# Kernel tuning notes

Measured on AMD Instinct MI355X. Metric: run time of the kernel, lower is better.

Reference implementation:

```python
import math
import jax, jax.numpy as jnp
from jax import lax

D_MODEL = 1024
BATCH = 2
SEQ = 8192
DEPTH = 1
DEC_BATCH = 32
DEC_SEQ = 4
PAST_LEN = 8192
PAGE_SIZE = 128

FOX_HEADS = 8
FOX_HEAD_DIM = 64
FOX_WIDTH = FOX_HEADS * FOX_HEAD_DIM
FORGET_BIAS_CENTER = 3.0
Q_BLOCK = 128
GDN_HEADS = 4
GDN_KEY_DIM = 128
GDN_VAL_DIM = 128
GDN_QK_WIDTH = GDN_HEADS * GDN_KEY_DIM
GDN_V_WIDTH = GDN_HEADS * GDN_VAL_DIM
GDN_CONV_WIDTH = 4
GDN_CONV_CH = 2 * GDN_QK_WIDTH + GDN_V_WIDTH
GDN_CHUNK = 64
D_FF = 4 * D_MODEL
PLE_DIM = 256
NORM_EPS = 1e-6
IN_SPLITS = (FOX_WIDTH, FOX_WIDTH, FOX_WIDTH, FOX_HEADS, GDN_CONV_CH, GDN_HEADS, GDN_HEADS, GDN_V_WIDTH, 2 * D_MODEL)
D_IN = 3 * FOX_WIDTH + FOX_HEADS + GDN_CONV_CH + 2 * GDN_HEADS + GDN_V_WIDTH + 2 * D_MODEL


def rmsnorm(x, g):
    xf = x.astype(jnp.float32)
    y = xf * lax.rsqrt(jnp.mean(xf * xf, axis=-1, keepdims=True) + NORM_EPS)
    return (y * g.astype(jnp.float32)).astype(x.dtype)


def l2norm(x):
    xf = x.astype(jnp.float32)
    return xf * lax.rsqrt(jnp.sum(xf * xf, axis=-1, keepdims=True) + NORM_EPS)


def split_columns(proj):
    outs = []
    start = 0
    for width in IN_SPLITS:
        outs.append(proj[..., start:start + width])
        start += width
    return outs


def fox_prompt_attend(q, k, v, logf):
    b, seq_len, h, dh = q.shape
    n_blocks = seq_len // Q_BLOCK
    cum = jnp.cumsum(logf, axis=1).transpose(0, 2, 1)
    q_blocks = jnp.moveaxis(q.reshape(b, n_blocks, Q_BLOCK, h, dh), 1, 0)
    cum_blocks = jnp.moveaxis(cum.reshape(b, h, n_blocks, Q_BLOCK), 2, 0)
    key_pos = jnp.arange(seq_len)
    scale = dh ** -0.5

    def one_block(args):
        blk, q_i, cum_i = args
        s = jnp.einsum('bqhd,bkhd->bhqk', q_i, k).astype(jnp.float32) * scale
        s = s + cum_i[..., :, None] - cum[:, :, None, :]
        q_pos = blk * Q_BLOCK + jnp.arange(Q_BLOCK)
        s = jnp.where(q_pos[:, None] >= key_pos[None, :], s, -jnp.inf)
        p = jax.nn.softmax(s, axis=-1).astype(v.dtype)
        return jnp.einsum('bhqk,bkhd->bqhd', p, v)

    out = lax.map(one_block, (jnp.arange(n_blocks), q_blocks, cum_blocks))
    return jnp.moveaxis(out, 0, 1).reshape(b, seq_len, h, dh)


def fox_sample_attend(q, k, v, logf, k_pool, v_pool, logf_pool, page_table):
    b, s_new, h, dh = q.shape
    n_pages = page_table.shape[1]
    past = n_pages * k_pool.shape[1]
    k_past = k_pool[page_table].reshape(b, past, h, dh)
    v_past = v_pool[page_table].reshape(b, past, h, dh)
    lf_past = logf_pool[page_table].reshape(b, past, h)
    k_all = jnp.concatenate([k_past.astype(k.dtype), k], axis=1)
    v_all = jnp.concatenate([v_past.astype(v.dtype), v], axis=1)
    cum = jnp.cumsum(jnp.concatenate([lf_past.astype(jnp.float32), logf], axis=1), axis=1).transpose(0, 2, 1)
    s = jnp.einsum('bqhd,bkhd->bhqk', q, k_all).astype(jnp.float32) * (dh ** -0.5)
    s = s + cum[:, :, past:, None] - cum[:, :, None, :]
    q_pos = past + jnp.arange(s_new)
    key_pos = jnp.arange(past + s_new)
    s = jnp.where(q_pos[:, None] >= key_pos[None, :], s, -jnp.inf)
    p = jax.nn.softmax(s, axis=-1).astype(v.dtype)
    return jnp.einsum('bhqk,bkhd->bqhd', p, v_all)


def causal_short_conv(x, buf, w):
    seq_len = x.shape[1]
    xp = jnp.concatenate([buf.astype(x.dtype), x], axis=1)
    y = w[0] * xp[:, 0:seq_len]
    for i in range(1, GDN_CONV_WIDTH):
        y = y + w[i] * xp[:, i:i + seq_len]
    return jax.nn.silu(y), xp[:, seq_len:]


def gated_delta_chunked(q, k, v, g, beta, s0):
    b, seq_len, h, dk = q.shape
    dv = v.shape[-1]
    c = math.gcd(seq_len, GDN_CHUNK)
    n = seq_len // c

    def to_chunks(a):
        a = a.reshape((b, n, c, h) + a.shape[3:])
        return jnp.moveaxis(a, 3, 1)

    qc, kc, vc, gc, bc = (to_chunks(a) for a in (q, k, v, g, beta))
    cum = jnp.cumsum(gc, axis=-1)
    idx = jnp.arange(c)
    causal = idx[:, None] >= idx[None, :]
    strict = idx[:, None] > idx[None, :]
    decay = jnp.exp(jnp.where(causal, cum[..., :, None] - cum[..., None, :], -jnp.inf))
    k_beta = kc * bc[..., None]
    amat = jnp.where(strict, jnp.einsum('bhnid,bhnjd->bhnij', k_beta, kc) * decay, 0.0)
    eye = jnp.eye(c, dtype=amat.dtype)
    tmat = lax.linalg.triangular_solve(amat + eye, jnp.broadcast_to(eye, amat.shape), left_side=True, lower=True)
    u = tmat @ (vc * bc[..., None])
    w = tmat @ (k_beta * jnp.exp(cum)[..., None])
    qk = jnp.einsum('bhnid,bhnjd->bhnij', qc, kc) * decay
    q_dec = qc * jnp.exp(cum)[..., None]
    k_dec = kc * jnp.exp(cum[..., -1:] - cum)[..., None]
    chunk_decay = jnp.exp(cum[..., -1])

    def step(state, xs):
        u_n, w_n, qk_n, q_n, k_n, d_n = xs
        v_new = u_n - w_n @ state
        o_n = q_n @ state + qk_n @ v_new
        state = state * d_n[..., None, None] + jnp.einsum('bhck,bhcv->bhkv', k_n, v_new)
        return state, o_n

    xs = tuple(jnp.moveaxis(a, 2, 0) for a in (u, w, qk, q_dec, k_dec, chunk_decay))
    s_final, o = lax.scan(step, s0, xs)
    o = jnp.moveaxis(jnp.moveaxis(o, 0, 2), 1, 3).reshape(b, seq_len, h, dv)
    return o, s_final


def hybrid_layer(x, ple, lw, attend_fn, conv_buf, ssm_state):
    b, seq_len, _ = x.shape
    f32 = jnp.float32
    xn = rmsnorm(x, lw['norm_mix_g'])
    proj = xn @ lw['w_in']
    fq, fk, fv, ff, gqkv, ga, gb, gz, gates = split_columns(proj)
    fq = rmsnorm(fq.reshape(b, seq_len, FOX_HEADS, FOX_HEAD_DIM), lw['fox_q_norm_g'])
    fk = rmsnorm(fk.reshape(b, seq_len, FOX_HEADS, FOX_HEAD_DIM), lw['fox_k_norm_g'])
    fv = fv.reshape(b, seq_len, FOX_HEADS, FOX_HEAD_DIM)
    logf = jax.nn.log_sigmoid((ff + lw['fox_f_bias']).astype(f32))
    o_a = attend_fn(fq, fk, fv, logf).reshape(b, seq_len, FOX_WIDTH)
    conv_out, conv_new = causal_short_conv(gqkv, conv_buf, lw['gdn_conv_w'])
    gq = conv_out[..., :GDN_QK_WIDTH].reshape(b, seq_len, GDN_HEADS, GDN_KEY_DIM)
    gk = conv_out[..., GDN_QK_WIDTH:2 * GDN_QK_WIDTH].reshape(b, seq_len, GDN_HEADS, GDN_KEY_DIM)
    gv = conv_out[..., 2 * GDN_QK_WIDTH:].reshape(b, seq_len, GDN_HEADS, GDN_VAL_DIM).astype(f32)
    gq = l2norm(gq) * (GDN_KEY_DIM ** -0.5)
    gk = l2norm(gk)
    log_decay = -jnp.exp(lw['gdn_a_log'].astype(f32)) * jax.nn.softplus(ga.astype(f32) + lw['gdn_dt_bias'].astype(f32))
    beta = jax.nn.sigmoid(gb.astype(f32))
    o_b, ssm_new = gated_delta_chunked(gq, gk, gv, log_decay, beta, ssm_state.astype(f32))
    o_b = rmsnorm(o_b, lw['gdn_out_norm_g']) * jax.nn.silu(gz.reshape(b, seq_len, GDN_HEADS, GDN_VAL_DIM).astype(f32))
    o_b = o_b.reshape(b, seq_len, GDN_V_WIDTH).astype(x.dtype)
    gate_a, gate_b = jnp.split(jax.nn.sigmoid(gates), 2, axis=-1)
    merged = gate_a * (o_a @ lw['w_branch_a']) + gate_b * (o_b @ lw['w_branch_b'])
    x = x + merged @ lw['w_out']
    h = rmsnorm(x, lw['norm_mlp_g'])
    x = x + jnp.square(jax.nn.relu(h @ lw['w_up'])) @ lw['w_down']
    ple_gate = jax.nn.sigmoid(rmsnorm(x, lw['norm_ple_g']) @ lw['w_ple_gate'])
    x = x + ple_gate * (ple @ lw['w_ple'])
    return x, (fk, fv, logf, conv_new, ssm_new)


def setup_inputs(seed: int = 0) -> dict:
    key = jax.random.key(seed)
    ks = jax.random.split(key, 32)
    f32 = jnp.float32
    n_pages = PAST_LEN // PAGE_SIZE
    n_used = DEC_BATCH * n_pages
    n_pool = n_used + (n_used + 3) // 4

    def nrm(k, shape, scale):
        return jax.random.normal(k, shape, f32) * scale

    dt = jnp.exp(jax.random.uniform(ks[16], (DEPTH, GDN_HEADS), f32, math.log(1e-3), math.log(1e-1)))
    return {
        'x_prompt': nrm(ks[0], (BATCH, SEQ, D_MODEL), 1.0),
        'x_sample': nrm(ks[1], (DEC_BATCH, DEC_SEQ, D_MODEL), 1.0),
        'p_prompt': nrm(ks[2], (DEPTH, BATCH, SEQ, PLE_DIM), 1.0),
        'p_sample': nrm(ks[3], (DEPTH, DEC_BATCH, DEC_SEQ, PLE_DIM), 1.0),
        'cache_k': nrm(ks[4], (DEPTH, n_pool, PAGE_SIZE, FOX_HEADS, FOX_HEAD_DIM), 1.0),
        'cache_v': nrm(ks[5], (DEPTH, n_pool, PAGE_SIZE, FOX_HEADS, FOX_HEAD_DIM), 1.0),
        'cache_logf': jax.nn.log_sigmoid(FORGET_BIAS_CENTER + nrm(ks[6], (DEPTH, n_pool, PAGE_SIZE, FOX_HEADS), 1.0)),
        'state_conv': nrm(ks[7], (DEPTH, DEC_BATCH, GDN_CONV_WIDTH - 1, GDN_CONV_CH), 1.0),
        'state_ssm': nrm(ks[8], (DEPTH, DEC_BATCH, GDN_HEADS, GDN_KEY_DIM, GDN_VAL_DIM), 0.3),
        'page_table': jax.random.permutation(ks[9], n_pool)[:n_used].reshape(DEC_BATCH, n_pages).astype(jnp.int32),
        'norm_mix_g': 1.0 + nrm(ks[10], (DEPTH, D_MODEL), 0.02),
        'w_in': nrm(ks[11], (DEPTH, D_MODEL, D_IN), D_MODEL ** -0.5),
        'fox_f_bias': FORGET_BIAS_CENTER + nrm(ks[12], (DEPTH, FOX_HEADS), 0.5),
        'fox_q_norm_g': 1.0 + nrm(ks[13], (DEPTH, FOX_HEAD_DIM), 0.02),
        'fox_k_norm_g': 1.0 + nrm(ks[14], (DEPTH, FOX_HEAD_DIM), 0.02),
        'gdn_conv_w': nrm(ks[15], (DEPTH, GDN_CONV_WIDTH, GDN_CONV_CH), GDN_CONV_WIDTH ** -0.5),
        'gdn_a_log': jnp.log(jax.random.uniform(ks[17], (DEPTH, GDN_HEADS), f32, 1.0, 16.0)),
        'gdn_dt_bias': dt + jnp.log(-jnp.expm1(-dt)),
        'gdn_out_norm_g': 1.0 + nrm(ks[18], (DEPTH, GDN_VAL_DIM), 0.02),
        'w_branch_a': nrm(ks[19], (DEPTH, FOX_WIDTH, D_MODEL), FOX_WIDTH ** -0.5),
        'w_branch_b': nrm(ks[20], (DEPTH, GDN_V_WIDTH, D_MODEL), GDN_V_WIDTH ** -0.5),
        'w_out': nrm(ks[21], (DEPTH, D_MODEL, D_MODEL), D_MODEL ** -0.5),
        'norm_mlp_g': 1.0 + nrm(ks[22], (DEPTH, D_MODEL), 0.02),
        'w_up': nrm(ks[23], (DEPTH, D_MODEL, D_FF), D_MODEL ** -0.5),
        'w_down': nrm(ks[24], (DEPTH, D_FF, D_MODEL), D_FF ** -0.5),
        'norm_ple_g': 1.0 + nrm(ks[25], (DEPTH, D_MODEL), 0.02),
        'w_ple_gate': nrm(ks[26], (DEPTH, D_MODEL, D_MODEL), D_MODEL ** -0.5),
        'w_ple': nrm(ks[27], (DEPTH, PLE_DIM, D_MODEL), PLE_DIM ** -0.5),
    }


def reference(x_prompt, x_sample, p_prompt, p_sample, cache_k, cache_v, cache_logf, state_conv, state_ssm, page_table,
              norm_mix_g, w_in, fox_f_bias, fox_q_norm_g, fox_k_norm_g, gdn_conv_w, gdn_a_log, gdn_dt_bias,
              gdn_out_norm_g, w_branch_a, w_branch_b, w_out, norm_mlp_g, w_up, w_down, norm_ple_g, w_ple_gate, w_ple):
    y_prompt = x_prompt
    y_sample = x_sample
# ... rest of the reference not shown
```

## Files before the change

### kernel.hip

```cpp
#include <hip/hip_runtime.h>
#include <cstdio>
#include <cstdint>
#include <cmath>

constexpr int D = 1024, SEQ = 8192, NB = 2, MP = NB * SEQ;
constexpr int DB = 32, DS = 4, MS = DB * DS;
constexpr int MT = MP + MS, MPAD = 16640;
constexpr int FH = 8, FD = 64, FW = 512;
constexpr int GH = 4, GK = 128, GV = 128, CCH = 1536, CW = 4;
constexpr int DFF = 4096, PLE = 256, DIN = 5648;
constexpr int PAST = 8192, PAGE = 128, NPAGES = 64;
constexpr int NIN = 5888;
constexpr float EPS = 1e-6f;
constexpr float C2 = 0.125f * 1.4426950408889634f;
constexpr float LOG2E = 1.4426950408889634f;

constexpr size_t OFF_YP = 0, OFF_YS = 16777216, OFF_KP = 16908288, OFF_VP = 25296896, OFF_LFP = 33685504, OFF_CVP = 33816576,
                 OFF_SSP = 33825792, OFF_KS = 33956864, OFF_VS = 34022400, OFF_LFS = 34087936, OFF_CVS = 34088960, OFF_SSS = 34236416, OUT_TOTAL = 36333568;

constexpr size_t MiB = 1u << 20;
constexpr size_t WS_CTL = 0, CTL_ZERO_BYTES = 1 * MiB;
constexpr size_t WS_WIN = 2 * MiB, WS_WAB = 14 * MiB, WS_WOUT = 16 * MiB, WS_WUP = 18 * MiB, WS_WDN = 26 * MiB, WS_WGT = 34 * MiB, WS_WPL = 36 * MiB;
constexpr size_t WS_XN = 40 * MiB, WS_QB = 74 * MiB, WS_KB = 91 * MiB, WS_VB = 108 * MiB, WS_GQ = 126 * MiB, WS_GZ = 176 * MiB, WS_GT = 194 * MiB;
constexpr size_t WS_GAB = 260 * MiB, WS_LGF = 261 * MiB, WS_CUM = 262 * MiB, WS_OAB = 264 * MiB, WS_MRG = 298 * MiB, WS_X1 = 332 * MiB, WS_X1B = 398 * MiB;
// ... 46 lines not shown
typedef unsigned short bf16_t;
typedef short bf16x8 __attribute__((ext_vector_type(8)));
typedef float f32x4 __attribute__((ext_vector_type(4)));
typedef unsigned u32x4 __attribute__((ext_vector_type(4)));
constexpr int BM = 256, BK = 64, HALF = 128, HTB = HALF * BK * 2  , STAGE_BYTES = 8 * HTB, NXCD = 8, WGM = 8;

__host__ __device__ __forceinline__ int lds_byte(int r, int c) { const int st = (r >> 4) * 2 + (c >> 5), rr = r & 15, cc = c & 31, ob = rr * 64 + cc * 2; return st * 1024 + (ob ^ (((ob >> 9) & 1) << 5)); }
__host__ __device__ __forceinline__ void stage_rc(int b, int& R, int& C) { const int st = b / 1024, sb = b % 1024, swz = sb ^ (((sb >> 9) & 1) << 5); R = (st >> 1) * 16 + swz / 64; C = (st & 1) * 32 + (swz % 64) / 2; }
__host__ __device__ __forceinline__ int perm32(int rho) { const int n = rho >> 4, i = rho & 15; return 8 * (i >> 2) + 4 * n + (i & 3); }

struct Unit { int pm, pn; };
struct Gemm { const bf16_t* A; const bf16_t* Bt; int M, N, K; };

struct StaticOrder {
    int nM, nN, nwg, G, c;
    __host__ __device__ void init(int M, int N, int G_, int c_) { nM = M / BM; nN = N / BM; nwg = nM * nN; G = G_; c = c_; }
    __host__ __device__ bool next(int i, Unit& u) const {
        const long L = (long)i * G + c; if (L >= nwg) return false;
        int wgid = (int)L; { const int q = nwg / NXCD, r = nwg % NXCD, xcd = wgid % NXCD, off = wgid / NXCD; wgid = (xcd < r ? xcd * (q + 1) : r * (q + 1) + (xcd - r) * q) + off; }
        const int nig = WGM * nN, gid = wgid / nig, fm = gid * WGM, gsz = (nM - fm) < WGM ? (nM - fm) : WGM;
        u.pm = fm + ((wgid % nig) % gsz); u.pn = (wgid % nig) / gsz; return true;
    }
    __device__ __forceinline__ void prefetch(int) const {}
    __device__ __forceinline__ void a_ready(const Unit&) const {}
    __device__ __forceinline__ void done(const Unit&) const {}
};
struct QueueOrder {
    unsigned* head; volatile PG8_LAS unsigned* slot; int nM, nN, nwg;
    __device__ __forceinline__ void init(int M, int N, unsigned* h, volatile PG8_LAS unsigned* s) { nM = M / BM; nN = N / BM; nwg = nM * nN; head = h; slot = s; }
    __device__ __forceinline__ void prefetch(int i) const { if (threadIdx.x == 0) slot[i & 1] = __hip_atomic_fetch_add(head, 1u, __ATOMIC_RELAXED, __HIP_MEMORY_SCOPE_AGENT); }
    __device__ __forceinline__ bool next(int i, Unit& u) const {
        if (i == 0) { __syncthreads(); prefetch(0); __syncthreads(); }
        const int idx = (int)slot[i & 1]; if (idx >= nwg) return false;
        const int nig = WGM * nN, gid = idx / nig, fm = gid * WGM, gsz = (nM - fm) < WGM ? (nM - fm) : WGM;
        u.pm = fm + ((idx % nig) % gsz); u.pn = (idx % nig) / gsz; return true;
    }
    __device__ __forceinline__ void a_ready(const Unit&) const {}
    __device__ __forceinline__ void done(const Unit&) const {}
};

__device__ __forceinline__ unsigned cvt_pk_bf16(float lo, float hi) { unsigned r; asm volatile("v_cvt_pk_bf16_f32 %0, %1, %2" : "=v"(r) : "v"(lo), "v"(hi)); return r; }
#define EPI_GEOM int t_ = threadIdx.x; asm volatile("" : "+v"(t_)); const int wid_ = t_ >> 6, wr = wid_ >> 2, wc = wid_ & 3, fr = t_ & 15, fq = (t_ & 63) >> 4;
__device__ __forceinline__ u32x4 pack8(const f32x4 v0, const f32x4 v1) { u32x4 w; w.x = cvt_pk_bf16(v0[0], v0[1]); w.y = cvt_pk_bf16(v0[2], v0[3]); w.z = cvt_pk_bf16(v1[0], v1[1]); w.w = cvt_pk_bf16(v1[2], v1[3]); return w; }
__device__ __forceinline__ float* out_row(float* out, size_t offp, size_t offs, int row, int width) {
    if (row < MP) return out + offp + (size_t)row * width;
    if (row < MT) return out + offs + (size_t)(row - MP) * width;
    return nullptr;
}
struct EpiIn {
    static constexpr bool PERM = true, AFTER_DRAIN = false, MIDK = false;
    bf16_t *QB, *KB, *VB, *GQ, *GZ, *GT; float *GAB, *LGF; float* out;
    const PG8_LAS float* par;
    __device__ __forceinline__ void operator()(const f32x4 (&acc)[2][2][4][2], const Unit& u, int, int, int, int) const {
        EPI_GEOM
        const int pn = u.pn; const int row0 = u.pm * BM + wr * 64 + fr;
// ... 255 lines not shown
#pragma unroll
                for (int n = 0; n < 2; ++n) acc[a][b][m][n] = (f32x4){0.f, 0.f, 0.f, 0.f};
    bf16x8 At[4][2], B0[2][2], B1[2][2];
    const char* cA = (const char*)g.A + (size_t)cur.pm * tstep; const char* cB = (const char*)g.Bt + (size_t)cur.pn * tstep;
    S.a_ready(cur);
    if constexpr (SP2) {
        PG8_STAGE(PG8_SB(0, 0), cB, voffB); PG8_STAGE(PG8_SB(0, 1), cB + hstep, voffB); PG8_STAGE(PG8_SA(0, 0), cA, voffA); PG8_STAGE(PG8_SA(0, 1), cA + hstep, voffA);
        if (wr == 1) PG8_BAR;
        PG8_WAIT_V(2); PG8_BAR;
        PG8_STAGE(PG8_SB(1, 0), cB + kstep, voffB); PG8_STAGE(PG8_SA(1, 0), cA + kstep, voffA); PG8_STAGE(PG8_SB(1, 1), cB + hstep + kstep, voffB);
        PG8_WAIT_V(6); PG8_BAR;
    } else {
        PG8_STAGE(PG8_SB(0, 0), cB, voffB); PG8_STAGE(PG8_SA(0, 0), cA, voffA); PG8_STAGE(PG8_SB(0, 1), cB + hstep, voffB); PG8_STAGE(PG8_SA(0, 1), cA + hstep, voffA);
        if (wr == 1) PG8_BAR;
        PG8_WAIT_V(4); PG8_BAR;
        PG8_STAGE(PG8_SB(1, 0), cB + kstep, voffB); PG8_STAGE(PG8_SA(1, 0), cA + kstep, voffA); PG8_STAGE(PG8_SB(1, 1), cB + hstep + kstep, voffB);
        PG8_WAIT_V(6); PG8_BAR;
    }
    for (;;) {
        S.prefetch(ui + 1);
        bool has_next = false; const char* nA = cA; const char* nB = cB;
#pragma unroll 1
        for (int t = 0; t < nt; t += 2) {
            if constexpr (Epi::MIDK) { if (t == (nt >> 1)) E.mid(acc, cur, wr, wc, fr, fq); }
            const bool last = (t == nt - 2);
            if (last) { has_next = S.next(ui + 1, nxt); if (has_next) { nA = (const char*)g.A + (size_t)nxt.pm * tstep; nB = (const char*)g.Bt + (size_t)nxt.pn * tstep; } }
            const char* a1 = cA + (size_t)(t + 1) * kstep;
            const char* a2 = last ? nA : cA + (size_t)(t + 2) * kstep; const char* b2 = last ? nB : cB + (size_t)(t + 2) * kstep;
            const char* a3 = a2 + kstep; const char* b3 = b2 + kstep;
            if (last && has_next) S.a_ready(nxt);
            if constexpr (SP2) {
            PG8_LDB(B0, 0, 0); PG8_LDB(B1, 0, 1); PG8_SCHED; PG8_LDA(At, 0, 0); PG8_STAGE(PG8_SA(1, 1), a1 + hstep, voffA);
            PG8_WAIT_V(8); PG8_WAIT_L(0); PG8_BAR; PG8_MMA(0, 0, At, B0); PG8_MMA(0, 1, At, B1); PG8_BAR; PG8_SCHED;
            PG8_LDA(At, 0, 1); PG8_STAGE(PG8_SB(0, 0), b2, voffB); PG8_STAGE(PG8_SB(0, 1), b2 + hstep, voffB); PG8_STAGE(PG8_SA(0, 0), a2, voffA);
            PG8_WAIT_V(8); PG8_WAIT_L(0); PG8_BAR; PG8_MMA(1, 0, At, B0); PG8_MMA(1, 1, At, B1); PG8_BAR; PG8_SCHED;
            PG8_LDB(B0, 1, 0); PG8_LDB(B1, 1, 1); PG8_SCHED; PG8_LDA(At, 1, 0); PG8_STAGE(PG8_SA(0, 1), a2 + hstep, voffA);
            PG8_WAIT_V(8); PG8_WAIT_L(0); PG8_BAR; PG8_MMA(0, 0, At, B0); PG8_MMA(0, 1, At, B1); PG8_BAR; PG8_SCHED;
            PG8_LDA(At, 1, 1); PG8_STAGE(PG8_SB(1, 0), b3, voffB); PG8_STAGE(PG8_SB(1, 1), b3 + hstep, voffB); PG8_STAGE(PG8_SA(1, 0), a3, voffA);
            PG8_WAIT_V(8); PG8_WAIT_L(0); PG8_BAR; PG8_MMA(1, 0, At, B0); PG8_MMA(1, 1, At, B1); PG8_BAR; PG8_SCHED;
            } else {
            PG8_LDB(B0, 0, 0); PG8_SCHED; PG8_LDA(At, 0, 0); PG8_STAGE(PG8_SA(1, 1), a1 + hstep, voffA);
            PG8_WAIT_L(8); PG8_BAR; PG8_WAIT_L(0); PG8_MMA(0, 0, At, B0); PG8_BAR; PG8_SCHED;
            PG8_LDB(B1, 0, 1); PG8_STAGE(PG8_SB(0, 0), b2, voffB);
            PG8_BAR; PG8_WAIT_L(0); PG8_MMA(0, 1, At, B1); PG8_BAR;
            PG8_LDA(At, 0, 1); PG8_STAGE(PG8_SA(0, 0), a2, voffA);
            PG8_BAR; PG8_WAIT_L(0); PG8_MMA(1, 0, At, B0); PG8_BAR; PG8_SCHED;
// ... 765 lines not shown
    for (int i = 0; i < 32; ++i) so[(size_t)i * 128] = S[i];
    {
        float ssj[4];
#pragma unroll
        for (int j = 0; j < 4; ++j) { const float v = wave_sum(ov[j] * ov[j]); if (F.lane == 0) red[j * 8 + F.wave] = v; }
        __syncthreads();
#pragma unroll
        for (int j = 0; j < 4; ++j) ssj[j] = red[j * 8] + red[j * 8 + 1];
        if (rg == 0) {
            const bf16* GZ = (const bf16*)(F.ws + WS_GZ); bf16* OAB = (bf16*)(F.ws + WS_OAB); const float gn = F.in[18][dv];
#pragma unroll
            for (int j = 0; j < 4; ++j) { const size_t row = MP + s * 4 + j; const float y = ov[j] * __builtin_amdgcn_rsqf(ssj[j] * (1.0f / 128.0f) + EPS) * gn * bf2f(GZ[row * 512 + h * 128 + dv]);
                OAB[row * D + 512 + h * 128 + dv] = (bf16)f2bf(y); }
        }
    }
    __syncthreads();
}
__device__ __forceinline__ void fox_cumsum_seg(Frame& F, int w) {
    int tid_o = threadIdx.x; asm volatile("" : "+v"(tid_o));
    const int b = w >> 7, seg = w & 127, i = tid_o >> 3, h = tid_o & 7;
    LAS float* part = (LAS float*)(F.lds + RING_OFF);
    const float* src = (const float*)(F.ws + WS_LGF) + (size_t)b * SEQ * 8;
    __syncthreads();
    float a = 0.f;
    { float a0 = 0.f, a1 = 0.f, a2 = 0.f, a3 = 0.f; int sgi = 0;
      for (; sgi + 8 <= seg; sgi += 8) { float v[8];
#pragma unroll
          for (int q = 0; q < 8; ++q) v[q] = src[(size_t)(64 * (sgi + q) + i) * 8 + h];
          a0 += v[0] + v[4]; a1 += v[1] + v[5]; a2 += v[2] + v[6]; a3 += v[3] + v[7]; }
      for (; sgi < seg; ++sgi) a0 += src[(size_t)(64 * sgi + i) * 8 + h];
      a = (a0 + a1) + (a2 + a3); }
    const float mine = src[(size_t)(64 * seg + i) * 8 + h];
    part[i * 8 + h] = a; part[512 + i * 8 + h] = mine;
    __syncthreads();
    float run = 0.f;
#pragma unroll 8
    for (int q = 0; q < 64; ++q) run += part[q * 8 + h];
    for (int q = 0; q <= i; ++q) run += part[512 + q * 8 + h];
    ((float*)(F.ws + WS_CUM))[((size_t)b * SEQ + 64 * seg + i) * 8 + h] = run * LOG2E;
    __syncthreads();
}
__device__ __forceinline__ void conv_out_job(Frame& F) {
    const bf16* GQ = (const bf16*)(F.ws + WS_GQ);
    for (int e = F.vcu * (NWAVES * 64) + F.tid; e < (NB * 3 + DB * 3) * CCH; e += F.G * NWAVES * 64) {
        const int rr = e / CCH, c = e % CCH;
        if (rr < NB * 3) { const int b = rr / 3, i = rr % 3; F.out[OFF_CVP + (size_t)rr * CCH + c] = bf2f(GQ[((size_t)b * SEQ + SEQ - 3 + i) * CCH + c]); }
        else { const int r2 = rr - NB * 3, s = r2 / 3, i = r2 % 3; F.out[OFF_CVS + (size_t)r2 * CCH + c] = bf2f(GQ[(size_t)(MP + s * 4 + 1 + i) * CCH + c]); }
    }
}
__device__ __forceinline__ void gdn_outnorm_rows(Frame& F) {
    const float* OG = (const float*)(F.ws + WS_OG); const bf16* GZ = (const bf16*)(F.ws + WS_GZ); bf16* OAB = (bf16*)(F.ws + WS_OAB);
    const int gw = F.vcu * NWAVES + F.wave, NGW = F.G * NWAVES, lane = F.lane;
    const f32x4 g0 = *(const f32x4*)(F.in[18] + (lane & 15) * 8), g1 = *(const f32x4*)(F.in[18] + (lane & 15) * 8 + 4);
    for (int m0 = gw; m0 < MP; m0 += 4 * NGW) {
        f32x4 a[4], c[4]; v4u z[4];
#pragma unroll
        for (int k = 0; k < 4; ++k) { const size_t m = (size_t)m0 + (size_t)k * NGW; a[k] = *(const f32x4*)(OG + m * 512 + lane * 8); c[k] = *(const f32x4*)(OG + m * 512 + lane * 8 + 4); z[k] = *(const v4u*)(GZ + m * 512 + lane * 8); }
#pragma unroll
        for (int k = 0; k < 4; ++k) { const size_t m = (size_t)m0 + (size_t)k * NGW;
            float ss = (a[k][0] * a[k][0] + a[k][1] * a[k][1]) + (a[k][2] * a[k][2] + a[k][3] * a[k][3]) + (c[k][0] * c[k][0] + c[k][1] * c[k][1]) + (c[k][2] * c[k][2] + c[k][3] * c[k][3]);
            ss = red16(ss);
            const float rs = __builtin_amdgcn_rsqf(ss * (1.0f / 128.0f) + EPS);
            v4u o; o.x = pk2(a[k][0] * rs * g0[0] * bflo(z[k].x), a[k][1] * rs * g0[1] * bfhi(z[k].x)); o.y = pk2(a[k][2] * rs * g0[2] * bflo(z[k].y), a[k][3] * rs * g0[3] * bfhi(z[k].y));
            o.z = pk2(c[k][0] * rs * g1[0] * bflo(z[k].z), c[k][1] * rs * g1[1] * bfhi(z[k].z)); o.w = pk2(c[k][2] * rs * g1[2] * bflo(z[k].w), c[k][3] * rs * g1[3] * bfhi(z[k].w));
            *(v4u*)(OAB + m * D + 512 + lane * 8) = o; }
    }
}
template <bool AF32, bool SUMSQ>
__device__ __forceinline__ void skinny_tile(const void* A, int lda, const bf16* Bt, int ldb, int n0, int k0, int k1, int wave, int lane, f32x4s& acc, float& ssq) {
    const int fr = lane & 15, fq = lane >> 4;
    acc = (f32x4s){0.f, 0.f, 0.f, 0.f}; float s = 0.f;
    const bf16* bp = Bt + (size_t)(n0 + fr) * ldb + 8 * fq;
    const float* apf = (const float*)A + (size_t)(16 * wave + fr) * lda + 8 * fq;
    const bf16* aph = (const bf16*)A + (size_t)(16 * wave + fr) * lda + 8 * fq;
#pragma unroll 8
    for (int k = k0; k < k1; k += 32) {
        const bf16x8 b = *(const bf16x8*)(bp + k);
        bf16x8 a;
        if constexpr (AF32) { const f32x4 x0 = *(const f32x4*)(apf + k), x1 = *(const f32x4*)(apf + k + 4);
            if constexpr (SUMSQ) s += (x0[0] * x0[0] + x0[1] * x0[1]) + (x0[2] * x0[2] + x0[3] * x0[3]) + (x1[0] * x1[0] + x1[1] * x1[1]) + (x1[2] * x1[2] + x1[3] * x1[3]);
            v4u p; p.x = pk2(x0[0], x0[1]); p.y = pk2(x0[2], x0[3]); p.z = pk2(x1[0], x1[1]); p.w = pk2(x1[2], x1[3]); a = __builtin_bit_cast(bf16x8, p);
        } else { const v4u p = *(const v4u*)(aph + k); a = __builtin_bit_cast(bf16x8, p);
// ... 99 lines not shown
__device__ __forceinline__ void sample_p9(Frame& F, int u) {
    int tid_o = threadIdx.x; asm volatile("" : "+v"(tid_o));
    const int lane = tid_o & 63, wave = __builtin_amdgcn_readfirstlane(tid_o >> 6), fr = lane & 15, fq = lane >> 4;
    if (u >= 128) return;
    const int cu = u >> 1, mh = u & 1;
    const float* X2 = (const float*)(F.ws + WS_X2) + (size_t)MP * D; const bf16* PL = (const bf16*)(F.ws + WS_PL) + (size_t)MP * D;
    f32x4s a; float ss;
    skinny_half<true, true>(X2, D, (const bf16*)(F.ws + WS_WGT), D, 16 * cu, 0, D, mh, wave, lane, F.lds + RING_OFF, a, ss);
    if (wave < 4) { const float rs = __builtin_amdgcn_rsqf(ss * (1.0f / D) + EPS);
#pragma unroll
        for (int i = 0; i < 4; ++i) { const int row = 64 * mh + 16 * wave + 4 * fq + i, col = 16 * cu + fr; const float r = __shfl(rs, 4 * fq + i);
            F.out[OFF_YS + (size_t)row * D + col] = X2[(size_t)row * D + col] + bf2f(PL[(size_t)row * D + col]) * __builtin_amdgcn_rcpf(1.0f + __expf(-a[i] * r)); } }
}
#ifndef MK_N_LAUNCHES
#define MK_N_LAUNCHES 1
#endif
constexpr int N_PHASES = 10;
__device__ __forceinline__ int q_fetch(Frame& F, int qi) {
    __syncthreads();
    if (F.tid == 0) F.MISC[16] = __hip_atomic_fetch_add((unsigned*)(F.ctl + CW_Q + 64 * qi), 1u, __ATOMIC_RELAXED, __HIP_MEMORY_SCOPE_AGENT);
    __syncthreads();
    return (int)F.MISC[16];
}
__device__ __forceinline__ void p2_publish(Frame& F) {
    asm volatile("s_waitcnt vmcnt(0)" ::: "memory"); __syncthreads();
    if (F.tid == 0) { __builtin_amdgcn_fence(__ATOMIC_RELEASE, "agent"); asm volatile("s_waitcnt vmcnt(0)" ::: "memory");
        (void)__hip_atomic_fetch_add((unsigned*)(F.ctl + CW_PROG + 64 * 16), 1u, __ATOMIC_RELAXED, __HIP_MEMORY_SCOPE_AGENT); }
}
__device__ __forceinline__ void p2_wait(Frame& F, unsigned* tmo) {
    if (F.tid == 0) { unsigned sp = 0;
        while (__hip_atomic_load((unsigned*)(F.ctl + CW_PROG + 64 * 16), __ATOMIC_RELAXED, __HIP_MEMORY_SCOPE_AGENT) < (unsigned)F.G) { __builtin_amdgcn_s_sleep(2);
            if ((++sp & 255u) == 0u) { if (__hip_atomic_load(tmo, __ATOMIC_RELAXED, __HIP_MEMORY_SCOPE_AGENT)) break; if (sp > (1u << 20)) { atomicAdd(tmo, 1u); break; } } }
        __builtin_amdgcn_fence(__ATOMIC_ACQUIRE, "agent"); asm volatile("s_waitcnt vmcnt(0)" ::: "memory"); }
    __syncthreads();
}
__global__ void __launch_bounds__(NWAVES * 64, 2) mk_fwd(Args args) {
    extern __shared__ __attribute__((aligned(16))) unsigned char lds[];
    Frame F;
    F.lds = (LAS unsigned char*)lds;
    F.MISC = (volatile LAS unsigned*)(F.lds + MISC_OFF);
    F.tid = threadIdx.x; F.lane = F.tid & 63; F.wave = __builtin_amdgcn_readfirstlane(F.tid >> 6);
    F.G = gridDim.x; { const int bx = blockIdx.x; F.vcu = (F.G % 8 == 0) ? (bx % 8) * (F.G / 8) + bx / 8 : bx; }
    F.ws = args.ws; F.out = args.out; F.ctl = (gu32*)(args.ws + WS_CTL);
#pragma unroll
    for (int i = 0; i < 28; ++i) F.in[i] = (const float*)args.in[i];
    F.page_table = (const int*)args.in[9];
    for (int u = F.tid; u < (LDS_BYTES - LDSCTL_OFF) / 4; u += NWAVES * 64) ((LAS unsigned*)(F.lds + LDSCTL_OFF))[u] = 0u;
    __syncthreads();
    XcdBarrier bar; bar.bar = (unsigned*)(F.ctl + CW_BAR); bar.x = 0; bar.st = nullptr;
    if (MK_N_LAUNCHES == 1) bar = xcd_barrier_post((unsigned*)(F.ctl + CW_BAR), F.MISC + 8);
#define GRID_BAR() do { if (MK_N_LAUNCHES == 1) xcd_barrier(bar); } while (0)
    const int lo = args.ph_lo, hi = args.ph_hi;
#ifndef PH_MASK
#define PH_MASK 0x3ff
#endif
#define IN(k) (((PH_MASK >> (k)) & 1) && lo <= (k) && (k) < hi)
#define BOTH(k) (IN(k) && IN((k) + 1))
    unsigned char* ws = args.ws;
    bf16* XN = (bf16*)(ws + WS_XN); bf16* QB = (bf16*)(ws + WS_QB); bf16* KB = (bf16*)(ws + WS_KB); bf16* VB = (bf16*)(ws + WS_VB);
    bf16* GQ = (bf16*)(ws + WS_GQ); bf16* GZ = (bf16*)(ws + WS_GZ); bf16* GT = (bf16*)(ws + WS_GT);
    float* GAB = (float*)(ws + WS_GAB); float* LGF = (float*)(ws + WS_LGF);
    bf16* OAB = (bf16*)(ws + WS_OAB); bf16* MRG = (bf16*)(ws + WS_MRG); float* X1 = (float*)(ws + WS_X1); bf16* X1B = (bf16*)(ws + WS_X1B);
    bf16* HB = (bf16*)(ws + WS_HB); float* X2 = (float*)(ws + WS_X2); bf16* X2B = (bf16*)(ws + WS_X2B); bf16* PL = (bf16*)(ws + WS_PL);
    float* SS1 = (float*)(F.ctl + CW_SS1); float* SS2 = (float*)(F.ctl + CW_SS2);

    if (IN(0)) { p0_prologue(F); if (BOTH(0)) GRID_BAR(); }
    if (IN(1)) {
        pg8::Gemm g{XN, (const bf16*)(ws + WS_WIN), MPAD, NIN, D}; pg8::QueueOrder S; S.init(MPAD, NIN, (unsigned*)(F.ctl + CW_Q + 64 * 6), F.MISC + 12);
        { LAS float* par = (LAS float*)(F.lds + MISC_OFF + 256);
          if (F.tid < 64) { par[F.tid] = F.in[13][F.tid]; par[64 + F.tid] = F.in[14][F.tid]; }
          if (F.tid < 8) par[128 + F.tid] = F.in[12][F.tid];
          if (F.tid < 4) { par[136 + F.tid] = -__expf(F.in[16][F.tid]); par[140 + F.tid] = F.in[17][F.tid]; }
          __syncthreads(); }
        pg8::EpiIn E{QB, KB, VB, GQ, GZ, GT, GAB, LGF, F.out, (const LAS float*)(F.lds + MISC_OFF + 256)};
        pg8::gemm_phase<pg8::EpiIn, pg8::QueueOrder, true, true>(F.lds + RING_OFF, g, S, E);
        if (BOTH(1)) GRID_BAR();
    }
    if (IN(2)) {
        for (int u = F.vcu; u < 1024; u += F.G) gdn_prep_unit<0>(F, u);
        if (F.vcu < NB * 128) fox_cumsum_seg(F, F.vcu);
        conv_out_job(F);
        if (BOTH(2)) p2_publish(F);
    }
    if (IN(3)) {
        { const int su = (F.G == 256) ? (((F.vcu & 31) < 4) ? (F.vcu >> 5) * 4 + (F.vcu & 31) : -1) : (F.vcu < 32 ? F.vcu : -1);
          if (su >= 0) { if (lo <= 2) p2_wait(F, (unsigned*)(F.ctl + CW_BAR) + XB_TMO); gdn_scan_unit<0>(F, su); } }
        for (;;) { const int u = q_fetch(F, 0); if (u >= DB * GH) break; gdn_sample_unit(F, u); }
        float qkb;
        { const float a = fabsf(F.in[13][F.lane]), c = fabsf(F.in[14][F.lane]); float ma = a, mc = c;
#pragma unroll
          for (int o = 1; o < 64; o <<= 1) { ma = fmaxf(ma, __shfl_xor(ma, o)); mc = fmaxf(mc, __shfl_xor(mc, o)); }
          qkb = 64.0f * ma * mc * C2 * 1.02f; }
        const int attn_first = F.vcu & 1;
#pragma unroll 1
        for (int pass = 0; pass < 2; ++pass) {
            if ((pass ^ attn_first) & 1) {
                if (lo <= 2) p2_wait(F, (unsigned*)(F.ctl + CW_BAR) + XB_TMO);
                for (;;) { const int u = q_fetch(F, 2); if (u >= NB * FH * 32) break; attn_unit(F, ((u & 15) << 5) | (31 - (u >> 4)), qkb); }
            } else {
                for (;;) { const int u2 = q_fetch(F, 1); if (u2 >= DB * NPAGES / 2) break; decode_unit<false>(F, 2 * u2, F.wave); decode_unit<false>(F, 2 * u2 + 1, F.wave); }
            }
        }
        if (BOTH(3)) GRID_BAR();
    }
    if (IN(4)) {
        for (int r = F.vcu * NWAVES + F.wave; r < DB * FH * DS; r += F.G * NWAVES) decode_combine_row(F, r);
        gdn_outnorm_rows(F);
        if (F.vcu >= F.G - 4) sample_zero_x2(F, F.vcu - (F.G - 4));
        if (BOTH(4)) GRID_BAR();
    }
    if (IN(5)) {
        { pg8::Gemm g{OAB, (const bf16*)(ws + WS_WAB), MP, D, D}; pg8::StaticOrder S; S.init(MP, D, F.G, (int)blockIdx.x);
          pg8::EpiMerge E{MRG, GT};
          pg8::gemm_phase<pg8::EpiMerge, pg8::StaticOrder, true, true>(F.lds + RING_OFF, g, S, E); }
        __syncthreads();
        { pg8::Gemm g{(const bf16*)(ws + WS_PLB), (const bf16*)(ws + WS_WPL), MP, D, PLE}; pg8::StaticOrder S; S.init(MP, D, F.G, (int)blockIdx.x);
          pg8::EpiBf<0> E{PL, D, nullptr};
          pg8::gemm_phase<pg8::EpiBf<0>, pg8::StaticOrder, true, true>(F.lds + RING_OFF, g, S, E); }
        sample_p5(F, (F.G == 256) ? (F.vcu & 31) * 8 + (F.vcu >> 5) : F.vcu);
        if (BOTH(5)) GRID_BAR();
    }
    if (IN(6)) {
        pg8::Gemm g{MRG, (const bf16*)(ws + WS_WOUT), MP, D, D}; pg8::StaticOrder S; S.init(MP, D, F.G, (int)blockIdx.x);
        pg8::EpiRes<false, false> E{F.in[0], X1B, SS1, nullptr};
        pg8::gemm_phase<pg8::EpiRes<false, false>, pg8::StaticOrder, true, true>(F.lds + RING_OFF, g, S, E);
        sample_p6(F, (F.G == 256) ? (((F.vcu & 31) < 16) ? (F.vcu & 31) * 8 + (F.vcu >> 5) : 1000) : F.vcu);
        if (BOTH(6)) GRID_BAR();
    }
    if (IN(7)) {
        pg8::Gemm g{X1B, (const bf16*)(ws + WS_WUP), MP, DFF, D}; pg8::StaticOrder S; S.init(MP, DFF, F.G, (int)blockIdx.x);
        pg8::EpiBf<2> E{HB, DFF, nullptr};
        pg8::gemm_phase<pg8::EpiBf<2>, pg8::StaticOrder, true, true>(F.lds + RING_OFF, g, S, E);
        sample_p7(F, F.vcu);
        if (BOTH(7)) GRID_BAR();
    }
    if (IN(8)) {
        { pg8::Gemm g{HB, (const bf16*)(ws + WS_WDN), MP, D, DFF}; pg8::StaticOrder S; S.init(MP, D, F.G, (int)blockIdx.x);
          pg8::EpiRes<true, true> E{X1B, X2B, SS2, SS1};
          pg8::gemm_phase<pg8::EpiRes<true, true>, pg8::StaticOrder, true, true>(F.lds + RING_OFF, g, S, E); }
        sample_p8(F, F.vcu);
        if (BOTH(8)) GRID_BAR();
    }
    if (IN(9)) {
        pg8::Gemm g{X2B, (const bf16*)(ws + WS_WGT), MP, D, D}; pg8::StaticOrder S; S.init(MP, D, F.G, (int)blockIdx.x);
        pg8::EpiFinal E{X2B, PL, SS2, F.out};
        pg8::gemm_phase<pg8::EpiFinal, pg8::StaticOrder, true, true>(F.lds + RING_OFF, g, S, E);
        sample_p9(F, (F.G == 256) ? (((F.vcu & 31) < 16) ? (F.vcu & 31) * 8 + (F.vcu >> 5) : 1000) : F.vcu);
    }
#undef IN
#undef BOTH
}

extern "C" void kernel_launch(void* const* d_in, const int* in_sizes, int n_in, void* d_out, int out_size, void* d_ws, size_t ws_size, hipStream_t stream) {
    static int grid = 0;
    if (grid == 0) {
        if (n_in != 28 || out_size != (int)OUT_TOTAL || ws_size < WS_END) { fprintf(stderr, "kernel_launch: unexpected shapes (n_in %d out %d ws %zu)\n", n_in, out_size, ws_size); grid = -1; return; }
        int dev = 0, cus = 0, per_cu = 0;
        if (hipGetDevice(&dev) != hipSuccess || hipDeviceGetAttribute(&cus, hipDeviceAttributeMultiprocessorCount, dev) != hipSuccess) { grid = -1; return; }
        if (hipFuncSetAttribute((const void*)mk_fwd, hipFuncAttributeMaxDynamicSharedMemorySize, LDS_BYTES) != hipSuccess) { fprintf(stderr, "kernel_launch: hipFuncSetAttribute failed\n"); grid = -1; return; }
        if (hipOccupancyMaxActiveBlocksPerMultiprocessor(&per_cu, (const void*)mk_fwd, NWAVES * 64, LDS_BYTES) != hipSuccess || per_cu < 1)
            fprintf(stderr, "kernel_launch: occupancy query reports %d workgroups per CU\n", per_cu);
        (void)hipGetLastError();
        grid = cus;
        if (cus != 256) fprintf(stderr, "kernel_launch: built for a 256-CU device (unit-to-workgroup maps assume 256 workgroups); this one reports %d\n", cus);
    }
    if (grid < 0) return;
    if (hipMemsetAsync((char*)d_ws + WS_CTL, 0, CTL_ZERO_BYTES, stream) != hipSuccess) return;
    Args a{};
    for (int i = 0; i < 28; ++i) a.in[i] = d_in[i];
// ... 5 lines not shown
```

Measured before the change: 1.007 ms.

## Replace grid barriers with group seams, move PLE GEMM, vectorize cumsum

Several unrelated changes land together. Full grid barriers between the later phases become per-XCD-group seam barriers, with a separate counter that lets the sample-path work wait only for the sample data it needs. The phase-2 publish is aggregated per XCD. The per-layer-embedding GEMM moves from phase 5 into phase 1 and uses the queue scheduler. The queue work-stealing prefetch is split into fetch and commit so the atomic latency overlaps K-loop work. The FoX cumsum segment reduction is vectorized with wave shuffles, and a grouped GDN out-norm variant overlaps decode combine with its loads. Together these aim to cut barrier stalls and tail imbalance, at the cost of more intricate synchronization and correctness risk.

```diff
diff --git a/kernel.hip b/kernel.hip
--- a/kernel.hip
+++ b/kernel.hip
@@ -92,15 +92,17 @@
         u.pm = fm + ((wgid % nig) % gsz); u.pn = (wgid % nig) / gsz; return true;
     }
     __device__ __forceinline__ void prefetch(int) const {}
+    __device__ __forceinline__ void commit(int) const {}
     __device__ __forceinline__ void a_ready(const Unit&) const {}
     __device__ __forceinline__ void done(const Unit&) const {}
 };
 struct QueueOrder {
-    unsigned* head; volatile PG8_LAS unsigned* slot; int nM, nN, nwg;
+    unsigned* head; volatile PG8_LAS unsigned* slot; int nM, nN, nwg; mutable unsigned pend;
     __device__ __forceinline__ void init(int M, int N, unsigned* h, volatile PG8_LAS unsigned* s) { nM = M / BM; nN = N / BM; nwg = nM * nN; head = h; slot = s; }
-    __device__ __forceinline__ void prefetch(int i) const { if (threadIdx.x == 0) slot[i & 1] = __hip_atomic_fetch_add(head, 1u, __ATOMIC_RELAXED, __HIP_MEMORY_SCOPE_AGENT); }
+    __device__ __forceinline__ void prefetch(int i) const { if (threadIdx.x == 0) pend = __hip_atomic_fetch_add(head, 1u, __ATOMIC_RELAXED, __HIP_MEMORY_SCOPE_AGENT); }
+    __device__ __forceinline__ void commit(int i) const { if (threadIdx.x == 0) slot[i & 1] = pend; }
     __device__ __forceinline__ bool next(int i, Unit& u) const {
-        if (i == 0) { __syncthreads(); prefetch(0); __syncthreads(); }
+        if (i == 0) { __syncthreads(); prefetch(0); commit(0); __syncthreads(); }
         const int idx = (int)slot[i & 1]; if (idx >= nwg) return false;
         const int nig = WGM * nN, gid = idx / nig, fm = gid * WGM, gsz = (nM - fm) < WGM ? (nM - fm) : WGM;
         u.pm = fm + ((idx % nig) % gsz); u.pn = (idx % nig) / gsz; return true;
@@ -402,6 +404,7 @@
         bool has_next = false; const char* nA = cA; const char* nB = cB;
 #pragma unroll 1
         for (int t = 0; t < nt; t += 2) {
+            if (t == ((nt >= 8) ? 4 : 0)) S.commit(ui + 1);
             if constexpr (Epi::MIDK) { if (t == (nt >> 1)) E.mid(acc, cur, wr, wc, fr, fq); }
             const bool last = (t == nt - 2);
             if (last) { has_next = S.next(ui + 1, nxt); if (has_next) { nA = (const char*)g.A + (size_t)nxt.pm * tstep; nB = (const char*)g.Bt + (size_t)nxt.pn * tstep; } }
@@ -1213,20 +1216,25 @@
     LAS float* part = (LAS float*)(F.lds + RING_OFF);
     const float* src = (const float*)(F.ws + WS_LGF) + (size_t)b * SEQ * 8;
     __syncthreads();
-    float a = 0.f;
-    { float a0 = 0.f, a1 = 0.f, a2 = 0.f, a3 = 0.f; int sgi = 0;
-      for (; sgi + 8 <= seg; sgi += 8) { float v[8];
-#pragma unroll
-          for (int q = 0; q < 8; ++q) v[q] = src[(size_t)(64 * (sgi + q) + i) * 8 + h];
-          a0 += v[0] + v[4]; a1 += v[1] + v[5]; a2 += v[2] + v[6]; a3 += v[3] + v[7]; }
-      for (; sgi < seg; ++sgi) a0 += src[(size_t)(64 * sgi + i) * 8 + h];
-      a = (a0 + a1) + (a2 + a3); }
+    { const int half = tid_o & 1, r0 = tid_o >> 1, nrows = 64 * seg; const f32x4* s4 = (const f32x4*)src;
+      f32x4 acc0 = {0.f, 0.f, 0.f, 0.f}, acc1 = acc0;
+      for (int base = 0; base < nrows; base += 16 * 256) { f32x4 v[16];
+#pragma unroll
+          for (int u = 0; u < 16; ++u) { const int row = base + 256 * u + r0; v[u] = (row < nrows) ? s4[(size_t)row * 2 + half] : (f32x4){0.f, 0.f, 0.f, 0.f}; }
+#pragma unroll
+          for (int u = 0; u < 16; u += 2) { acc0 += v[u]; acc1 += v[u + 1]; } }
+      f32x4 acc = acc0 + acc1;
+#pragma unroll
+      for (int o = 2; o < 64; o <<= 1) {
+#pragma unroll
+          for (int c = 0; c < 4; ++c) acc[c] += __shfl_xor(acc[c], o); }
+      if ((tid_o & 63) < 2) *(LAS f32x4*)(part + ((tid_o >> 6) * 2 + half) * 4) = acc; }
     const float mine = src[(size_t)(64 * seg + i) * 8 + h];
-    part[i * 8 + h] = a; part[512 + i * 8 + h] = mine;
+    part[512 + i * 8 + h] = mine;
     __syncthreads();
     float run = 0.f;
-#pragma unroll 8
-    for (int q = 0; q < 64; ++q) run += part[q * 8 + h];
+#pragma unroll
+    for (int wv = 0; wv < 8; ++wv) run += part[(wv * 2 + (h >> 2)) * 4 + (h & 3)];
     for (int q = 0; q <= i; ++q) run += part[512 + q * 8 + h];
     ((float*)(F.ws + WS_CUM))[((size_t)b * SEQ + 64 * seg + i) * 8 + h] = run * LOG2E;
     __syncthreads();
@@ -1249,6 +1257,27 @@
         for (int k = 0; k < 4; ++k) { const size_t m = (size_t)m0 + (size_t)k * NGW; a[k] = *(const f32x4*)(OG + m * 512 + lane * 8); c[k] = *(const f32x4*)(OG + m * 512 + lane * 8 + 4); z[k] = *(const v4u*)(GZ + m * 512 + lane * 8); }
 #pragma unroll
         for (int k = 0; k < 4; ++k) { const size_t m = (size_t)m0 + (size_t)k * NGW;
+            float ss = (a[k][0] * a[k][0] + a[k][1] * a[k][1]) + (a[k][2] * a[k][2] + a[k][3] * a[k][3]) + (c[k][0] * c[k][0] + c[k][1] * c[k][1]) + (c[k][2] * c[k][2] + c[k][3] * c[k][3]);
+            ss = red16(ss);
+            const float rs = __builtin_amdgcn_rsqf(ss * (1.0f / 128.0f) + EPS);
+            v4u o; o.x = pk2(a[k][0] * rs * g0[0] * bflo(z[k].x), a[k][1] * rs * g0[1] * bfhi(z[k].x)); o.y = pk2(a[k][2] * rs * g0[2] * bflo(z[k].y), a[k][3] * rs * g0[3] * bfhi(z[k].y));
+            o.z = pk2(c[k][0] * rs * g1[0] * bflo(z[k].z), c[k][1] * rs * g1[1] * bfhi(z[k].z)); o.w = pk2(c[k][2] * rs * g1[2] * bflo(z[k].w), c[k][3] * rs * g1[3] * bfhi(z[k].w));
+            *(v4u*)(OAB + m * D + 512 + lane * 8) = o; }
+    }
+}
+template <class Mid>
+__device__ __forceinline__ void gdn_outnorm_rows_grp(Frame& F, Mid mid) {
+    const float* OG = (const float*)(F.ws + WS_OG); const bf16* GZ = (const bf16*)(F.ws + WS_GZ); bf16* OAB = (bf16*)(F.ws + WS_OAB);
+    const int gw = F.vcu * NWAVES + F.wave, NGW = F.G * NWAVES, lane = F.lane;
+    const f32x4 g0 = *(const f32x4*)(F.in[18] + (lane & 15) * 8), g1 = *(const f32x4*)(F.in[18] + (lane & 15) * 8 + 4);
+    const int rbase = (F.vcu >> 5) * 2048 + (F.vcu & 31) * NWAVES + F.wave;
+    { const int m0 = rbase;
+        f32x4 a[8], c[8]; v4u z[8];
+#pragma unroll
+        for (int k = 0; k < 8; ++k) { const size_t m = (size_t)m0 + (size_t)k * 256; a[k] = *(const f32x4*)(OG + m * 512 + lane * 8); c[k] = *(const f32x4*)(OG + m * 512 + lane * 8 + 4); z[k] = *(const v4u*)(GZ + m * 512 + lane * 8); }
+        mid();
+#pragma unroll
+        for (int k = 0; k < 8; ++k) { const size_t m = (size_t)m0 + (size_t)k * 256;
             float ss = (a[k][0] * a[k][0] + a[k][1] * a[k][1]) + (a[k][2] * a[k][2] + a[k][3] * a[k][3]) + (c[k][0] * c[k][0] + c[k][1] * c[k][1]) + (c[k][2] * c[k][2] + c[k][3] * c[k][3]);
             ss = red16(ss);
             const float rs = __builtin_amdgcn_rsqf(ss * (1.0f / 128.0f) + EPS);
@@ -1394,14 +1423,46 @@
     __syncthreads();
     return (int)F.MISC[16];
 }
-__device__ __forceinline__ void p2_publish(Frame& F) {
+__device__ __forceinline__ void p2_publish(Frame& F, const XcdBarrier& xb) {
     asm volatile("s_waitcnt vmcnt(0)" ::: "memory"); __syncthreads();
-    if (F.tid == 0) { __builtin_amdgcn_fence(__ATOMIC_RELEASE, "agent"); asm volatile("s_waitcnt vmcnt(0)" ::: "memory");
-        (void)__hip_atomic_fetch_add((unsigned*)(F.ctl + CW_PROG + 64 * 16), 1u, __ATOMIC_RELAXED, __HIP_MEMORY_SCOPE_AGENT); }
+    if (F.tid == 0) {
+        if (MK_N_LAUNCHES == 1) {
+            __builtin_amdgcn_s_waitcnt(0);
+            const unsigned nloc = xb.st[0];
+            const unsigned old = __hip_atomic_fetch_add((unsigned*)(F.ctl + CW_PROG + 64 * (144 + (int)xb.x)), 1u, __ATOMIC_RELAXED, __HIP_MEMORY_SCOPE_AGENT);
+            if (old + 1u == nloc) { __builtin_amdgcn_fence(__ATOMIC_RELEASE, "agent"); asm volatile("s_waitcnt vmcnt(0)" ::: "memory");
+                (void)__hip_atomic_fetch_add((unsigned*)(F.ctl + CW_PROG + 64 * 16), nloc, __ATOMIC_RELAXED, __HIP_MEMORY_SCOPE_AGENT); }
+        } else { __builtin_amdgcn_fence(__ATOMIC_RELEASE, "agent"); asm volatile("s_waitcnt vmcnt(0)" ::: "memory");
+            (void)__hip_atomic_fetch_add((unsigned*)(F.ctl + CW_PROG + 64 * 16), 1u, __ATOMIC_RELAXED, __HIP_MEMORY_SCOPE_AGENT); } }
 }
 __device__ __forceinline__ void p2_wait(Frame& F, unsigned* tmo) {
     if (F.tid == 0) { unsigned sp = 0;
         while (__hip_atomic_load((unsigned*)(F.ctl + CW_PROG + 64 * 16), __ATOMIC_RELAXED, __HIP_MEMORY_SCOPE_AGENT) < (unsigned)F.G) { __builtin_amdgcn_s_sleep(2);
+            if ((++sp & 255u) == 0u) { if (__hip_atomic_load(tmo, __ATOMIC_RELAXED, __HIP_MEMORY_SCOPE_AGENT)) break; if (sp > (1u << 20)) { atomicAdd(tmo, 1u); break; } } }
+        __builtin_amdgcn_fence(__ATOMIC_ACQUIRE, "agent"); asm volatile("s_waitcnt vmcnt(0)" ::: "memory"); }
+    __syncthreads();
+}
+__device__ __forceinline__ void seam_arrive_wait(Frame& F, int k, unsigned* tmo) {
+    asm volatile("s_waitcnt vmcnt(0)" ::: "memory"); __syncthreads();
+    if (F.tid == 0) {
+        __builtin_amdgcn_s_waitcnt(0);
+        const int g = (int)blockIdx.x & 7;
+        unsigned* gc = (unsigned*)(F.ctl + CW_PROG + 64 * (32 + 8 * k + g)); unsigned* gg = (unsigned*)(F.ctl + CW_PROG + 64 * (96 + 8 * k + g));
+        const unsigned target = (unsigned)F.G >> 3;
+        const unsigned old = __hip_atomic_fetch_add(gc, 1u, __ATOMIC_RELAXED, __HIP_MEMORY_SCOPE_AGENT);
+        if (old + 1u == target) {
+            (void)__hip_atomic_fetch_add(gg, 1u, __ATOMIC_RELAXED, __HIP_MEMORY_SCOPE_AGENT);
+            __builtin_amdgcn_fence(__ATOMIC_RELEASE, "agent"); asm volatile("s_waitcnt vmcnt(0)" ::: "memory");
+            (void)__hip_atomic_fetch_add((unsigned*)(F.ctl + CW_PROG + 64 * (72 + k)), target, __ATOMIC_RELAXED, __HIP_MEMORY_SCOPE_AGENT);
+        } else { unsigned sp = 0;
+            while (__hip_atomic_load(gg, __ATOMIC_RELAXED, __HIP_MEMORY_SCOPE_AGENT) == 0u) { __builtin_amdgcn_s_sleep(1);
+                if ((++sp & 255u) == 0u) { if (__hip_atomic_load(tmo, __ATOMIC_RELAXED, __HIP_MEMORY_SCOPE_AGENT)) break; if (sp > (1u << 20)) { atomicAdd(tmo, 1u); break; } } } }
+        __builtin_amdgcn_fence(__ATOMIC_ACQUIRE, "agent"); asm volatile("s_waitcnt vmcnt(0)" ::: "memory"); }
+    __syncthreads();
+}
+__device__ __forceinline__ void sample_wait(Frame& F, int k, unsigned* tmo) {
+    if (F.tid == 0) { unsigned* sc = (unsigned*)(F.ctl + CW_PROG + 64 * (72 + k)); unsigned sp = 0;
+        while (__hip_atomic_load(sc, __ATOMIC_RELAXED, __HIP_MEMORY_SCOPE_AGENT) < (unsigned)F.G) { __builtin_amdgcn_s_sleep(2);
             if ((++sp & 255u) == 0u) { if (__hip_atomic_load(tmo, __ATOMIC_RELAXED, __HIP_MEMORY_SCOPE_AGENT)) break; if (sp > (1u << 20)) { atomicAdd(tmo, 1u); break; } } }
         __builtin_amdgcn_fence(__ATOMIC_ACQUIRE, "agent"); asm volatile("s_waitcnt vmcnt(0)" ::: "memory"); }
     __syncthreads();
@@ -1420,8 +1481,13 @@
     for (int u = F.tid; u < (LDS_BYTES - LDSCTL_OFF) / 4; u += NWAVES * 64) ((LAS unsigned*)(F.lds + LDSCTL_OFF))[u] = 0u;
     __syncthreads();
     XcdBarrier bar; bar.bar = (unsigned*)(F.ctl + CW_BAR); bar.x = 0; bar.st = nullptr;
-    if (MK_N_LAUNCHES == 1) bar = xcd_barrier_post((unsigned*)(F.ctl + CW_BAR), F.MISC + 8);
+    if (MK_N_LAUNCHES == 1) { bar = xcd_barrier_post((unsigned*)(F.ctl + CW_BAR), F.MISC + 8);
+        if (F.tid == 0) (void)__hip_atomic_fetch_or((unsigned*)(F.ctl + CW_PROG + 64 * (80 + ((int)blockIdx.x & 7))), 1u << bar.x, __ATOMIC_RELAXED, __HIP_MEMORY_SCOPE_AGENT); }
 #define GRID_BAR() do { if (MK_N_LAUNCHES == 1) xcd_barrier(bar); } while (0)
+    bool grp = false;
+    unsigned* const tmo = (unsigned*)(F.ctl + CW_BAR) + XB_TMO;
+#define SEAM(k) do { if (grp) seam_arrive_wait(F, (k), tmo); else GRID_BAR(); } while (0)
+#define SAMPLE_WAIT(k) do { if (grp) sample_wait(F, (k), tmo); } while (0)
     const int lo = args.ph_lo, hi = args.ph_hi;
 #ifndef PH_MASK
 #define PH_MASK 0x3ff
@@ -1446,13 +1512,17 @@
           __syncthreads(); }
         pg8::EpiIn E{QB, KB, VB, GQ, GZ, GT, GAB, LGF, F.out, (const LAS float*)(F.lds + MISC_OFF + 256)};
         pg8::gemm_phase<pg8::EpiIn, pg8::QueueOrder, true, true>(F.lds + RING_OFF, g, S, E);
+        __syncthreads();
+        { pg8::Gemm g2{(const bf16*)(ws + WS_PLB), (const bf16*)(ws + WS_WPL), MP, D, PLE}; pg8::QueueOrder S2; S2.init(MP, D, (unsigned*)(F.ctl + CW_Q + 64 * 7), F.MISC + 12);
+          pg8::EpiBf<0> E2{PL, D, nullptr};
+          pg8::gemm_phase<pg8::EpiBf<0>, pg8::QueueOrder, true, true>(F.lds + RING_OFF, g2, S2, E2); }
         if (BOTH(1)) GRID_BAR();
     }
     if (IN(2)) {
         for (int u = F.vcu; u < 1024; u += F.G) gdn_prep_unit<0>(F, u);
         if (F.vcu < NB * 128) fox_cumsum_seg(F, F.vcu);
         conv_out_job(F);
-        if (BOTH(2)) p2_publish(F);
+        if (BOTH(2)) p2_publish(F, bar);
     }
     if (IN(3)) {
         { const int su = (F.G == 256) ? (((F.vcu & 31) < 4) ? (F.vcu >> 5) * 4 + (F.vcu & 31) : -1) : (F.vcu < 32 ? F.vcu : -1);
@@ -1476,47 +1546,53 @@
         if (BOTH(3)) GRID_BAR();
     }
     if (IN(4)) {
-        for (int r = F.vcu * NWAVES + F.wave; r < DB * FH * DS; r += F.G * NWAVES) decode_combine_row(F, r);
-        gdn_outnorm_rows(F);
+        if (MK_N_LAUNCHES == 1 && gridDim.x == 256) {
+            if (F.tid == 0) { unsigned ok = 1u;
+                for (int g = 0; g < 8; ++g) { const unsigned w = __hip_atomic_load((unsigned*)(F.ctl + CW_PROG + 64 * (80 + g)), __ATOMIC_RELAXED, __HIP_MEMORY_SCOPE_AGENT); ok &= (__builtin_popcount(w) == 1) ? 1u : 0u; }
+                F.MISC[20] = ok; }
+            __syncthreads(); grp = __builtin_amdgcn_readfirstlane((int)F.MISC[20]) != 0; }
+auto combine = [&]() { for (int r = F.vcu * NWAVES + F.wave; r < DB * FH * DS; r += F.G * NWAVES) decode_combine_row(F, r); };
+        if (grp) gdn_outnorm_rows_grp(F, combine); else { combine(); gdn_outnorm_rows(F); }
         if (F.vcu >= F.G - 4) sample_zero_x2(F, F.vcu - (F.G - 4));
-        if (BOTH(4)) GRID_BAR();
+        if (BOTH(4)) SEAM(4);
     }
     if (IN(5)) {
         { pg8::Gemm g{OAB, (const bf16*)(ws + WS_WAB), MP, D, D}; pg8::StaticOrder S; S.init(MP, D, F.G, (int)blockIdx.x);
           pg8::EpiMerge E{MRG, GT};
           pg8::gemm_phase<pg8::EpiMerge, pg8::StaticOrder, true, true>(F.lds + RING_OFF, g, S, E); }
-        __syncthreads();
-        { pg8::Gemm g{(const bf16*)(ws + WS_PLB), (const bf16*)(ws + WS_WPL), MP, D, PLE}; pg8::StaticOrder S; S.init(MP, D, F.G, (int)blockIdx.x);
-          pg8::EpiBf<0> E{PL, D, nullptr};
-          pg8::gemm_phase<pg8::EpiBf<0>, pg8::StaticOrder, true, true>(F.lds + RING_OFF, g, S, E); }
+        SAMPLE_WAIT(4);
         sample_p5(F, (F.G == 256) ? (F.vcu & 31) * 8 + (F.vcu >> 5) : F.vcu);
-        if (BOTH(5)) GRID_BAR();
+        if (BOTH(5)) SEAM(0);
     }
     if (IN(6)) {
         pg8::Gemm g{MRG, (const bf16*)(ws + WS_WOUT), MP, D, D}; pg8::StaticOrder S; S.init(MP, D, F.G, (int)blockIdx.x);
         pg8::EpiRes<false, false> E{F.in[0], X1B, SS1, nullptr};
         pg8::gemm_phase<pg8::EpiRes<false, false>, pg8::StaticOrder, true, true>(F.lds + RING_OFF, g, S, E);
+        SAMPLE_WAIT(0);
         sample_p6(F, (F.G == 256) ? (((F.vcu & 31) < 16) ? (F.vcu & 31) * 8 + (F.vcu >> 5) : 1000) : F.vcu);
-        if (BOTH(6)) GRID_BAR();
+        if (BOTH(6)) SEAM(1);
     }
     if (IN(7)) {
         pg8::Gemm g{X1B, (const bf16*)(ws + WS_WUP), MP, DFF, D}; pg8::StaticOrder S; S.init(MP, DFF, F.G, (int)blockIdx.x);
         pg8::EpiBf<2> E{HB, DFF, nullptr};
         pg8::gemm_phase<pg8::EpiBf<2>, pg8::StaticOrder, true, true>(F.lds + RING_OFF, g, S, E);
+        SAMPLE_WAIT(1);
         sample_p7(F, F.vcu);
-        if (BOTH(7)) GRID_BAR();
+        if (BOTH(7)) SEAM(2);
     }
     if (IN(8)) {
         { pg8::Gemm g{HB, (const bf16*)(ws + WS_WDN), MP, D, DFF}; pg8::StaticOrder S; S.init(MP, D, F.G, (int)blockIdx.x);
           pg8::EpiRes<true, true> E{X1B, X2B, SS2, SS1};
           pg8::gemm_phase<pg8::EpiRes<true, true>, pg8::StaticOrder, true, true>(F.lds + RING_OFF, g, S, E); }
+        SAMPLE_WAIT(2);
         sample_p8(F, F.vcu);
-        if (BOTH(8)) GRID_BAR();
+        if (BOTH(8)) SEAM(3);
     }
     if (IN(9)) {
         pg8::Gemm g{X2B, (const bf16*)(ws + WS_WGT), MP, D, D}; pg8::StaticOrder S; S.init(MP, D, F.G, (int)blockIdx.x);
         pg8::EpiFinal E{X2B, PL, SS2, F.out};
         pg8::gemm_phase<pg8::EpiFinal, pg8::StaticOrder, true, true>(F.lds + RING_OFF, g, S, E);
+        SAMPLE_WAIT(3);
         sample_p9(F, (F.G == 256) ? (((F.vcu & 31) < 16) ? (F.vcu & 31) * 8 + (F.vcu >> 5) : 1000) : F.vcu);
     }
 #undef IN
```

Result: faster. 980.5 us (-2.6%).
